# Kernel optimization log

Measured on AMD Instinct MI355X. Metric: run time of the kernel, lower is better.

## Reference

```python
"""Hybrid streaming-encoder trunk: DEPTH layers of a macaron hybrid block.

Each layer (pre-RMSNorm, plain residual adds):
  x = x + 1/2 * SwiGLU_1(RMSNorm(x))
  h = RMSNorm(x); z = h @ w_in   (single combined projection, columns partitioned)
     head group A (16 channel blocks, width 1024): Griffin recurrent branch
        gelu(gate) * RG-LRU(causal depthwise conv4(x_branch))
     head group B (8 heads x 128, width 1024): chunked attention, chunk 64,
        each chunk attends to itself + previous 8 chunks (gathered 9-chunk band),
        learned per-head relative-position bias on clipped distance
     y = concat(RMSNorm_A(yA), RMSNorm_B(yB)) @ w_out ; x = x + y
  x = x + 1/2 * SwiGLU_2(RMSNorm(x))
Final RMSNorm.

Input x: (BATCH, SEQ, D_MODEL) float32. Output: (BATCH, SEQ, D_MODEL).
Per-layer parameters are stacked along a leading DEPTH axis.
"""
import jax, jax.numpy as jnp
from jax import lax
import numpy as np

D_MODEL = 2048
BATCH = 16
SEQ = 2048
DEPTH = 2

CHUNK = 64
LEFT_CHUNKS = 8
BAND_CHUNKS = LEFT_CHUNKS + 1
D_MIX = D_MODEL
D_LRU = D_MIX // 2
LRU_HEADS = 16
LRU_BLOCK = D_LRU // LRU_HEADS
CONV_WIDTH = 4
LRU_C = 8.0
D_ATT = D_MIX - D_LRU
ATT_HEADS = 8
HEAD_DIM = D_ATT // ATT_HEADS
MAX_REL = 128
N_REL = 2 * MAX_REL + 1
D_FF = 5632
D_IN = 2 * D_LRU + 3 * D_ATT
EPS = 1e-6
NEG_INF = -1e30


def rmsnorm(x, g):
    xf = x.astype(jnp.float32)
    y = xf * lax.rsqrt(jnp.mean(xf * xf, axis=-1, keepdims=True) + EPS)
    return (y * g.astype(jnp.float32)).astype(x.dtype)


def swiglu(h, w_gate, w_up, w_down):
    return (jax.nn.silu(h @ w_gate) * (h @ w_up)) @ w_down


def causal_dwconv(x, w, b):
    s = x.shape[1]
    xp = jnp.pad(x, ((0, 0), (CONV_WIDTH - 1, 0), (0, 0)))
    y = b
    for k in range(CONV_WIDTH):
        y = y + xp[:, k:k + s] * w[k]
    return y


def block_diag_linear(x, w, b):
    bsz, s, _ = x.shape
    xh = x.reshape(bsz, s, LRU_HEADS, LRU_BLOCK)
    return jnp.einsum('bshi,hij->bshj', xh, w).reshape(bsz, s, D_LRU) + b


def _lin_rec_combine(e1, e2):
    a1, b1 = e1
    a2, b2 = e2
    return a1 * a2, a2 * b1 + b2


def rg_lru(x, w_a, b_a, w_x, b_x, lam):
    r = jax.nn.sigmoid(block_diag_linear(x, w_a, b_a)).astype(jnp.float32)
    i = jax.nn.sigmoid(block_diag_linear(x, w_x, b_x)).astype(jnp.float32)
    log_a = -LRU_C * r * jax.nn.softplus(-lam.astype(jnp.float32))
    a = jnp.exp(log_a)
    mult = jnp.sqrt(-jnp.expm1(2.0 * log_a))
    u = mult * i * x.astype(jnp.float32)
    _, h = lax.associative_scan(_lin_rec_combine, (a, u), axis=1)
    return h.astype(x.dtype)


def chunk_attention(q, k, v, rel_table):
    bsz, s, _ = q.shape
    nc = s // CHUNK
    q = q.reshape(bsz, nc, CHUNK, ATT_HEADS, HEAD_DIM)
    k = k.reshape(bsz, nc, CHUNK, ATT_HEADS, HEAD_DIM)
    v = v.reshape(bsz, nc, CHUNK, ATT_HEADS, HEAD_DIM)
    pad = ((0, 0), (LEFT_CHUNKS, 0), (0, 0), (0, 0), (0, 0))
    kp = jnp.pad(k, pad)
    vp = jnp.pad(v, pad)
    band_idx = np.arange(nc)[:, None] + np.arange(BAND_CHUNKS)[None, :]
    nk = BAND_CHUNKS * CHUNK
    kb = kp[:, band_idx].reshape(bsz, nc, nk, ATT_HEADS, HEAD_DIM)
    vb = vp[:, band_idx].reshape(bsz, nc, nk, ATT_HEADS, HEAD_DIM)
    scores = jnp.einsum('bcqhd,bckhd->bhcqk', q, kb).astype(jnp.float32) * (HEAD_DIM ** -0.5)
    key_off = (np.arange(BAND_CHUNKS)[:, None] * CHUNK - LEFT_CHUNKS * CHUNK
               + np.arange(CHUNK)[None, :]).reshape(-1)
    rel = key_off[None, :] - np.arange(CHUNK)[:, None]
    rel_idx = np.clip(rel, -MAX_REL, MAX_REL) + MAX_REL
    bias = rel_table[:, rel_idx].astype(jnp.float32)
    valid = (np.arange(nc)[:, None] - LEFT_CHUNKS + np.arange(BAND_CHUNKS)[None, :]) >= 0
    valid = np.repeat(valid, CHUNK, axis=1)
    scores = scores + bias[None, :, None]
    scores = jnp.where(valid[None, None, :, None, :], scores, NEG_INF)
    p = jax.nn.softmax(scores, axis=-1).astype(v.dtype)
    o = jnp.einsum('bhcqk,bckhd->bcqhd', p, vb)
    return o.reshape(bsz, s, D_ATT)


def setup_inputs(seed: int = 0) -> dict:
    key = jax.random.key(seed)
    ks = jax.random.split(key, 24)
    f32 = jnp.float32

    def nrm(k, shape, fan_in):
        return jax.random.normal(k, shape, f32) * (fan_in ** -0.5)

    def gain(k, shape):
        return 1.0 + 0.02 * jax.random.normal(k, shape, f32)

    u = jax.random.uniform(ks[13], (DEPTH, D_LRU), f32, 0.9, 0.999)
    sig = u ** (1.0 / LRU_C)
    lam = jnp.log(sig) - jnp.log1p(-sig)
    return {
        "x": jax.random.normal(ks[0], (BATCH, SEQ, D_MODEL), f32),
        "ffn1_norm": gain(ks[1], (DEPTH, D_MODEL)),
        "ffn1_w_gate": nrm(ks[2], (DEPTH, D_MODEL, D_FF), D_MODEL),
        "ffn1_w_up": nrm(ks[3], (DEPTH, D_MODEL, D_FF), D_MODEL),
        "ffn1_w_down": nrm(ks[4], (DEPTH, D_FF, D_MODEL), D_FF),
        "mix_norm": gain(ks[5], (DEPTH, D_MODEL)),
        "w_in": nrm(ks[6], (DEPTH, D_MODEL, D_IN), D_MODEL),
        "conv_w": nrm(ks[7], (DEPTH, CONV_WIDTH, D_LRU), CONV_WIDTH),
        "conv_b": 0.01 * jax.random.normal(ks[8], (DEPTH, D_LRU), f32),
        "lru_gate_a_w": nrm(ks[9], (DEPTH, LRU_HEADS, LRU_BLOCK, LRU_BLOCK), LRU_BLOCK),
        "lru_gate_a_b": 0.01 * jax.random.normal(ks[10], (DEPTH, D_LRU), f32),
        "lru_gate_x_w": nrm(ks[11], (DEPTH, LRU_HEADS, LRU_BLOCK, LRU_BLOCK), LRU_BLOCK),
        "lru_gate_x_b": 0.01 * jax.random.normal(ks[12], (DEPTH, D_LRU), f32),
        "lru_lambda": lam,
        "rel_bias": 0.1 * jax.random.normal(ks[14], (DEPTH, ATT_HEADS, N_REL), f32),
        "lru_out_norm": gain(ks[15], (DEPTH, D_LRU)),
        "att_out_norm": gain(ks[16], (DEPTH, D_ATT)),
        "w_out": nrm(ks[17], (DEPTH, D_MIX, D_MODEL), D_MIX),
        "ffn2_norm": gain(ks[18], (DEPTH, D_MODEL)),
        "ffn2_w_gate": nrm(ks[19], (DEPTH, D_MODEL, D_FF), D_MODEL),
        "ffn2_w_up": nrm(ks[20], (DEPTH, D_MODEL, D_FF), D_MODEL),
        "ffn2_w_down": nrm(ks[21], (DEPTH, D_FF, D_MODEL), D_FF),
        "final_norm": gain(ks[22], (D_MODEL,)),
    }


def reference(x, ffn1_norm, ffn1_w_gate, ffn1_w_up, ffn1_w_down, mix_norm, w_in,
              conv_w, conv_b, lru_gate_a_w, lru_gate_a_b, lru_gate_x_w, lru_gate_x_b,
              lru_lambda, rel_bias, lru_out_norm, att_out_norm, w_out,
              ffn2_norm, ffn2_w_gate, ffn2_w_up, ffn2_w_down, final_norm):
    splits = [D_LRU, 2 * D_LRU, 2 * D_LRU + D_ATT, 2 * D_LRU + 2 * D_ATT]
    for l in range(DEPTH):
        h = rmsnorm(x, ffn1_norm[l])
        x = x + 0.5 * swiglu(h, ffn1_w_gate[l], ffn1_w_up[l], ffn1_w_down[l])
        h = rmsnorm(x, mix_norm[l])
        z = h @ w_in[l]
        xl, gl, q, k, v = jnp.split(z, splits, axis=-1)
        xl = causal_dwconv(xl, conv_w[l], conv_b[l])
        y_lru = rg_lru(xl, lru_gate_a_w[l], lru_gate_a_b[l], lru_gate_x_w[l],
                       lru_gate_x_b[l], lru_lambda[l]) * jax.nn.gelu(gl)
        y_att = chunk_attention(q, k, v, rel_bias[l])
        y = jnp.concatenate([rmsnorm(y_lru, lru_out_norm[l]),
                             rmsnorm(y_att, att_out_norm[l])], axis=-1)
        x = x + y @ w_out[l]
        h = rmsnorm(x, ffn2_norm[l])
        x = x + 0.5 * swiglu(h, ffn2_w_gate[l], ffn2_w_up[l], ffn2_w_down[l])
    return rmsnorm(x, final_norm)
```

## Files before the change

### kernel.hip

```cpp
#include <hip/hip_runtime.h>
#include <hip/hip_cooperative_groups.h>
#include <cstdio>
#include <cstdint>
namespace cg = cooperative_groups;

#define LAS __attribute__((address_space(3)))
#define LAUNDER(v) asm volatile("" : "+v"(v))
typedef unsigned short bf16_t;
typedef short bf16x8 __attribute__((ext_vector_type(8)));
typedef float f32x4 __attribute__((ext_vector_type(4)));
typedef float f32x2 __attribute__((ext_vector_type(2)));
typedef unsigned u32x4 __attribute__((ext_vector_type(4)));
typedef unsigned u32x2 __attribute__((ext_vector_type(2)));

constexpr int NB = 16, SEQ = 2048, M = NB * SEQ, D = 2048, FF = 5632, DIN = 5120, DL = 1024, NH = 8, HD = 128, NREL = 257, DEPTH = 2;
constexpr int ZLD = 3072;
constexpr float EPS = 1e-6f;
constexpr float LOG2E = 1.4426950408889634f;

constexpr size_t MiB = 1u << 20;
constexpr size_t SZ_WGU = (size_t)2 * FF * D * 2, SZ_WD = (size_t)D * FF * 2, SZ_WIN = (size_t)DIN * D * 2, SZ_WOUT = (size_t)D * D * 2;
constexpr size_t OFF_WGU1 = 0, OFF_WD1 = OFF_WGU1 + SZ_WGU, OFF_WIN = OFF_WD1 + SZ_WD, OFF_WOUT = OFF_WIN + SZ_WIN, OFF_WGU2 = OFF_WOUT + SZ_WOUT, OFF_WD2 = OFF_WGU2 + SZ_WGU;
constexpr size_t LAYER_W = OFF_WD2 + SZ_WD;
static_assert(LAYER_W == 160 * MiB, "weights per layer");
// ... 336 lines not shown
            for (int b = 0; b < 2; ++b)
#pragma unroll
                for (int m = 0; m < 4; ++m)
#pragma unroll
                    for (int n = 0; n < 2; ++n) acc[a][b][m][n] = (f32x4){0.f, 0.f, 0.f, 0.f};
        cur = nxt; cA = nA; cB = nB; ++ui;
        if constexpr (ALIGN_EPI) { if (wr == 1) PG8_BAR; }
    }
    PG8_WAIT_V(0);
    if constexpr (!ALIGN_EPI) { if (wr == 0) PG8_BAR; }
    PG8_BAR;
#undef PG8_SA
#undef PG8_SB
#undef PG8_STAGE
#undef PG8_LDA
#undef PG8_LDB
#undef PG8_MMA
#undef PG8_WAIT_V
#undef PG8_WAIT_L
#undef PG8_BAR
#undef PG8_SCHED
}
}

#define LDS_WAIT() asm volatile("s_waitcnt lgkmcnt(0)" ::: "memory")

__device__ __forceinline__ float wave_sum(float v) {
#pragma unroll
    for (int o = 1; o < 64; o <<= 1) v += __shfl_xor(v, o);
    return v;
}

__device__ __forceinline__ void p0_transpose_item(const float* W, const float* gain, int K, int N, bf16_t* WT, int ilv, LAS float* scr, int item, int lane, const float* gain2 = nullptr) {
    const int nblk = N / 32, kb = item / nblk, nb = item % nblk, k0 = 64 * kb, n0 = 32 * nb;
#pragma unroll 8
    for (int i = 0; i < 32; ++i) { const int kk = 2 * i + (lane >> 5); scr[kk * 33 + (lane & 31)] = W[(size_t)(k0 + kk) * N + n0 + (lane & 31)]; }
    LDS_WAIT(); asm volatile("" ::: "memory");
    const int c = lane & 7;
    f32x4 g0 = (f32x4){1.f, 1.f, 1.f, 1.f}, g1 = g0;
    if (gain) { const float* gp = (gain2 && k0 >= 1024) ? gain2 + (k0 - 1024) : gain + k0; g0 = *(const f32x4*)(gp + 8 * c); g1 = *(const f32x4*)(gp + 8 * c + 4); }
#pragma unroll
    for (int j = 0; j < 4; ++j) { const int n = (lane >> 3) + 8 * j; const LAS float* s = scr + (8 * c) * 33 + n;
        u32x4 o; o.x = cvt_pk_bf16(s[0 * 33] * g0.x, s[1 * 33] * g0.y); o.y = cvt_pk_bf16(s[2 * 33] * g0.z, s[3 * 33] * g0.w); o.z = cvt_pk_bf16(s[4 * 33] * g1.x, s[5 * 33] * g1.y); o.w = cvt_pk_bf16(s[6 * 33] * g1.z, s[7 * 33] * g1.w);
        const int nn = n0 + n; const int row = ilv < 0 ? nn : ((nn >> 7) * 256 + (nn & 127) + ilv);
        *(u32x4*)(WT + (size_t)row * K + k0 + 8 * c) = o; }
    LDS_WAIT(); asm volatile("" ::: "memory");
}

__device__ __forceinline__ void rms_rows_bf16(const float* x, const float* g, bf16_t* out, int gw, int NGW, int lane) {
    LAUNDER(lane);
    f32x4 gv[8];
#pragma unroll
    for (int j = 0; j < 8; ++j) gv[j] = *(const f32x4*)(g + 4 * lane + 256 * j);
    for (int m = gw; m < M; m += NGW) {
        const f32x4* xr = (const f32x4*)(x + (size_t)m * D) + lane; f32x4 v[8]; float s = 0.f;
#pragma unroll
        for (int j = 0; j < 8; ++j) { v[j] = xr[64 * j]; s += (v[j].x * v[j].x + v[j].y * v[j].y) + (v[j].z * v[j].z + v[j].w * v[j].w); }
        const float rstd = 1.0f / sqrtf(wave_sum(s) * (1.0f / D) + EPS);
        u32x2* o8 = (u32x2*)(out + (size_t)m * D) + lane;
#pragma unroll
        for (int j = 0; j < 8; ++j) { const f32x4 o = v[j] * rstd * gv[j]; u32x2 w; w.x = cvt_pk_bf16(o.x, o.y); w.y = cvt_pk_bf16(o.z, o.w); o8[64 * j] = w; }
    }
}
__device__ __forceinline__ void cast_rows_bf16(const float* x, bf16_t* out, float* ssq, int gw, int NGW, int lane) {
    LAUNDER(lane);
    for (int m = gw; m < M; m += NGW) {
        const f32x4* xr = (const f32x4*)(x + (size_t)m * D) + lane; f32x4 v[8]; float s = 0.f;
#pragma unroll
        for (int j = 0; j < 8; ++j) { v[j] = xr[64 * j]; s += (v[j].x * v[j].x + v[j].y * v[j].y) + (v[j].z * v[j].z + v[j].w * v[j].w); }
        s = wave_sum(s);
        if (lane == 0) { f32x4* pp = (f32x4*)(ssq + (size_t)m * 8); pp[0] = (f32x4){s, 0.f, 0.f, 0.f}; pp[1] = (f32x4){0.f, 0.f, 0.f, 0.f}; }
        u32x2* o8 = (u32x2*)(out + (size_t)m * D) + lane;
#pragma unroll
        for (int j = 0; j < 8; ++j) { u32x2 w; w.x = cvt_pk_bf16(v[j].x, v[j].y); w.y = cvt_pk_bf16(v[j].z, v[j].w); o8[64 * j] = w; }
    }
}
__device__ __forceinline__ void rms_rows_f32_inplace(float* x, const float* g, int gw, int NGW, int lane) {
    LAUNDER(lane);
    f32x4 gv[8];
#pragma unroll
    for (int j = 0; j < 8; ++j) gv[j] = *(const f32x4*)(g + 4 * lane + 256 * j);
    for (int m = gw; m < M; m += NGW) {
        f32x4* xr = (f32x4*)(x + (size_t)m * D) + lane; f32x4 v[8]; float s = 0.f;
#pragma unroll
        for (int j = 0; j < 8; ++j) { v[j] = xr[64 * j]; s += (v[j].x * v[j].x + v[j].y * v[j].y) + (v[j].z * v[j].z + v[j].w * v[j].w); }
        const float rstd = 1.0f / sqrtf(wave_sum(s) * (1.0f / D) + EPS);
#pragma unroll
        for (int j = 0; j < 8; ++j) xr[64 * j] = v[j] * rstd * gv[j];
    }
}
__device__ __forceinline__ void rms_rows_bf16_to_f32(const bf16_t* x, const float* g, float* out, int gw, int NGW, int lane) {
    LAUNDER(lane);
    f32x4 gv[4][2];
#pragma unroll
    for (int j = 0; j < 4; ++j) { const float* gp = g + 512 * j + 8 * lane; gv[j][0] = *(const f32x4*)gp; gv[j][1] = *(const f32x4*)(gp + 4); }
    for (int m = gw; m < M; m += NGW) {
        const u32x4* xr = (const u32x4*)(x + (size_t)m * D) + lane; u32x4 raw[4]; float s = 0.f;
#pragma unroll
        for (int j = 0; j < 4; ++j) raw[j] = xr[64 * j];
        float v[4][8];
#pragma unroll
        for (int j = 0; j < 4; ++j) {
            v[j][0] = bf_lo(raw[j].x); v[j][1] = bf_hi(raw[j].x); v[j][2] = bf_lo(raw[j].y); v[j][3] = bf_hi(raw[j].y);
            v[j][4] = bf_lo(raw[j].z); v[j][5] = bf_hi(raw[j].z); v[j][6] = bf_lo(raw[j].w); v[j][7] = bf_hi(raw[j].w);
#pragma unroll
            for (int e = 0; e < 8; ++e) s += v[j][e] * v[j][e];
        }
        const float rstd = 1.0f / sqrtf(wave_sum(s) * (1.0f / D) + EPS);
        f32x4* orow = (f32x4*)(out + (size_t)m * D + 8 * lane);
#pragma unroll
        for (int j = 0; j < 4; ++j) {
            orow[128 * j] = (f32x4){v[j][0] * rstd * gv[j][0].x, v[j][1] * rstd * gv[j][0].y, v[j][2] * rstd * gv[j][0].z, v[j][3] * rstd * gv[j][0].w};
            orow[128 * j + 1] = (f32x4){v[j][4] * rstd * gv[j][1].x, v[j][5] * rstd * gv[j][1].y, v[j][6] * rstd * gv[j][1].z, v[j][7] * rstd * gv[j][1].w};
        }
    }
}
__device__ __forceinline__ void ynorm_rows(bf16_t* y, const float* g_lru, const float* g_att, int gw, int NGW, int lane) {
    LAUNDER(lane);
    f32x4 gv[4][2];
#pragma unroll
    for (int j = 0; j < 4; ++j) { const float* gp = (j < 2 ? g_lru + 512 * j : g_att + 512 * (j - 2)) + 8 * lane; gv[j][0] = *(const f32x4*)gp; gv[j][1] = *(const f32x4*)(gp + 4); }
    for (int m = gw; m < M; m += NGW) {
        u32x4* yr = (u32x4*)(y + (size_t)m * D) + lane; u32x4 raw[4]; float s0 = 0.f, s1 = 0.f;
#pragma unroll
        for (int j = 0; j < 4; ++j) raw[j] = yr[64 * j];
        float v[4][8];
#pragma unroll
        for (int j = 0; j < 4; ++j) {
            v[j][0] = bf_lo(raw[j].x); v[j][1] = bf_hi(raw[j].x); v[j][2] = bf_lo(raw[j].y); v[j][3] = bf_hi(raw[j].y);
            v[j][4] = bf_lo(raw[j].z); v[j][5] = bf_hi(raw[j].z); v[j][6] = bf_lo(raw[j].w); v[j][7] = bf_hi(raw[j].w);
            float s = 0.f;
#pragma unroll
            for (int e = 0; e < 8; ++e) s += v[j][e] * v[j][e];
            if (j < 2) s0 += s; else s1 += s;
        }
        const float r0 = 1.0f / sqrtf(wave_sum(s0) * (1.0f / 1024.f) + EPS), r1 = 1.0f / sqrtf(wave_sum(s1) * (1.0f / 1024.f) + EPS);
#pragma unroll
        for (int j = 0; j < 4; ++j) { const float r = j < 2 ? r0 : r1; u32x4 w;
            w.x = cvt_pk_bf16(v[j][0] * r * gv[j][0].x, v[j][1] * r * gv[j][0].y); w.y = cvt_pk_bf16(v[j][2] * r * gv[j][0].z, v[j][3] * r * gv[j][0].w);
            w.z = cvt_pk_bf16(v[j][4] * r * gv[j][1].x, v[j][5] * r * gv[j][1].y); w.w = cvt_pk_bf16(v[j][6] * r * gv[j][1].z, v[j][7] * r * gv[j][1].w);
            yr[64 * j] = w; }
    }
}

constexpr int LM_BIAS = 0;
constexpr int LM_CW = 8448;
constexpr int LM_CB = 9472;
constexpr int LM_P = 10240;
constexpr int LM_H = 18432;
__device__ __forceinline__ void lru_unit(LAS unsigned char* lds, const bf16_t* zm, bf16_t* yraw, float* yp, const float* conv_w, const float* conv_b, const float* wa, const float* ba,
                                         const float* wx, const float* bx, const float* lam, int b, int hb, int tid) {
    LAUNDER(tid);
    const int lane = tid & 63, w = tid >> 6, fr = lane & 15, fq = lane >> 4;
    LAS float* cwL = (LAS float*)(lds + LM_CW); LAS float* cbL = (LAS float*)(lds + LM_CB); LAS float* PL = (LAS float*)(lds + LM_P); LAS float* HL = (LAS float*)(lds + LM_H);
    if (tid < 256) cwL[tid] = conv_w[(tid >> 6) * DL + hb * 64 + (tid & 63)];
    else if (tid < 320) cbL[tid - 256] = conv_b[hb * 64 + tid - 256];
    bf16x8 WA[4][2], WX[4][2];
#pragma unroll
    for (int nt = 0; nt < 4; ++nt)
#pragma unroll
        for (int ks = 0; ks < 2; ++ks) {
            const float* pa = wa + ((size_t)hb * 64 + ks * 32 + 8 * fq) * 64 + nt * 16 + fr; const float* px = wx + ((size_t)hb * 64 + ks * 32 + 8 * fq) * 64 + nt * 16 + fr;
            u32x4 ua, ux;
            ua.x = cvt_pk_bf16(pa[0 * 64], pa[1 * 64]); ua.y = cvt_pk_bf16(pa[2 * 64], pa[3 * 64]); ua.z = cvt_pk_bf16(pa[4 * 64], pa[5 * 64]); ua.w = cvt_pk_bf16(pa[6 * 64], pa[7 * 64]);
            ux.x = cvt_pk_bf16(px[0 * 64], px[1 * 64]); ux.y = cvt_pk_bf16(px[2 * 64], px[3 * 64]); ux.z = cvt_pk_bf16(px[4 * 64], px[5 * 64]); ux.w = cvt_pk_bf16(px[6 * 64], px[7 * 64]);
            WA[nt][ks] = __builtin_bit_cast(bf16x8, ua); WX[nt][ks] = __builtin_bit_cast(bf16x8, ux);
        }
    bf16x8 ID[2];
#pragma unroll
    for (int p = 0; p < 2; ++p)
#pragma unroll
        for (int e = 0; e < 8; ++e) ID[p][e] = (8 * fq + e == 16 * p + fr) ? (short)0x3F80 : (short)0;
    float pba[4], pbx[4], pcl[4];
#pragma unroll
    for (int nt = 0; nt < 4; ++nt) { const int c = hb * 64 + nt * 16 + fr; pba[nt] = ba[c]; pbx[nt] = bx[c]; pcl[nt] = -8.0f * log1pf(expf(-lam[c])); }
    __syncthreads();
    float hst[4], pst[4];
    const bf16_t* zb = zm + (size_t)b * SEQ * ZLD + hb * 64;
    const int tbaseA = 256 * w + (fr >> 2) * 64 + (fr & 3);
    const int tbaseD = 256 * w + fq * 64;
#pragma unroll 1
    for (int pass = 0; pass < 2; ++pass) {
        if (pass == 0) {
#pragma unroll
            for (int nt = 0; nt < 4; ++nt) { hst[nt] = 0.f; pst[nt] = 1.f; }
        }
        u32x4 XR[2][4], GR[2];
        {
            const int tA = tbaseA;
#pragma unroll
            for (int ks = 0; ks < 2; ++ks) {
                const int ch0 = ks * 32 + 8 * fq;
#pragma unroll
                for (int tap = 0; tap < 4; ++tap) { const int t = tA - 3 + tap; const int tt = t >= 0 ? t : 0; XR[ks][tap] = *(const u32x4*)(zb + (size_t)tt * ZLD + ch0); }
                GR[ks] = *(const u32x4*)(zb + (size_t)tA * ZLD + 1024 + ch0);
            }
        }
#pragma unroll 1
        for (int i = 0; i < 16; ++i) {
            const int tA = tbaseA + i * 4;
            const int tN = tbaseA + (i < 15 ? i + 1 : i) * 4;
            u32x4 XN[2][4], GN[2];
#pragma unroll
            for (int ks = 0; ks < 2; ++ks) {
                const int ch0 = ks * 32 + 8 * fq;
#pragma unroll
                for (int tap = 0; tap < 4; ++tap) { const int t = tN - 3 + tap; const int tt = t >= 0 ? t : 0; XN[ks][tap] = *(const u32x4*)(zb + (size_t)tt * ZLD + ch0); }
                GN[ks] = *(const u32x4*)(zb + (size_t)tN * ZLD + 1024 + ch0);
            }
            bf16x8 XC[2], GL[2];
#pragma unroll
            for (int ks = 0; ks < 2; ++ks) {
                const int ch0 = ks * 32 + 8 * fq;
                const f32x4 c0 = *(const LAS f32x4*)(cbL + ch0), c1 = *(const LAS f32x4*)(cbL + ch0 + 4);
                float a8[8] = {c0.x, c0.y, c0.z, c0.w, c1.x, c1.y, c1.z, c1.w};
#pragma unroll
                for (int tap = 0; tap < 4; ++tap) {
                    const bool ok = (tA - 3 + tap) >= 0;
                    u32x4 xr = XR[ks][tap];
                    if (!ok) xr = (u32x4){0u, 0u, 0u, 0u};
                    const f32x4 w0 = *(const LAS f32x4*)(cwL + tap * 64 + ch0), w1 = *(const LAS f32x4*)(cwL + tap * 64 + ch0 + 4);
                    a8[0] += w0.x * bf_lo(xr.x); a8[1] += w0.y * bf_hi(xr.x); a8[2] += w0.z * bf_lo(xr.y); a8[3] += w0.w * bf_hi(xr.y);
                    a8[4] += w1.x * bf_lo(xr.z); a8[5] += w1.y * bf_hi(xr.z); a8[6] += w1.z * bf_lo(xr.w); a8[7] += w1.w * bf_hi(xr.w);
                }
                u32x4 pk; pk.x = cvt_pk_bf16(a8[0], a8[1]); pk.y = cvt_pk_bf16(a8[2], a8[3]); pk.z = cvt_pk_bf16(a8[4], a8[5]); pk.w = cvt_pk_bf16(a8[6], a8[7]);
                XC[ks] = __builtin_bit_cast(bf16x8, pk);
                GL[ks] = __builtin_bit_cast(bf16x8, GR[ks]);
            }
            float psq[4] = {0.f, 0.f, 0.f, 0.f};
#pragma unroll
            for (int nt = 0; nt < 4; ++nt) {
                f32x4 ga = (f32x4){0.f, 0.f, 0.f, 0.f}, gx = ga, xo = ga, go = ga;
#pragma unroll
                for (int ks = 0; ks < 2; ++ks) { ga = __builtin_amdgcn_mfma_f32_16x16x32_bf16(XC[ks], WA[nt][ks], ga, 0, 0, 0); gx = __builtin_amdgcn_mfma_f32_16x16x32_bf16(XC[ks], WX[nt][ks], gx, 0, 0, 0); }
                xo = __builtin_amdgcn_mfma_f32_16x16x32_bf16(XC[nt >> 1], ID[nt & 1], xo, 0, 0, 0);
                if (pass) go = __builtin_amdgcn_mfma_f32_16x16x32_bf16(GL[nt >> 1], ID[nt & 1], go, 0, 0, 0);
#pragma unroll
                for (int j = 0; j < 4; ++j) {
                    const float r = sigmoidf_(ga[j] + pba[nt]), ig = sigmoidf_(gx[j] + pbx[nt]);
                    const float la = pcl[nt] * r;
                    const float a = fast_exp2(la * LOG2E);
                    const float x2 = 2.0f * la;
                    float ome = -x2 * (1.0f + x2 * 0.5f * (1.0f + x2 * (1.0f / 3.0f)));
                    if (x2 < -0.03f) ome = 1.0f - a * a;
                    const float u = sqrtf(ome) * ig * xo[j];
                    hst[nt] = a * hst[nt] + u;
                    if (pass == 0) pst[nt] *= a;
                    else {
                        const float gv = go[j];
                        const float gel = gv * sigmoidf_(1.5957691216057308f * (gv + 0.044715f * gv * gv * gv));
                        const float ov = hst[nt] * gel; psq[j] += ov * ov;
                        const unsigned o = cvt_pk_bf16(ov, 0.f);
                        yraw[(size_t)(b * SEQ + tbaseD + i * 4 + j) * D + hb * 64 + nt * 16 + fr] = (bf16_t)(o & 0xffffu);
                    }
                }
            }
            if (pass) {
#pragma unroll
                for (int j = 0; j < 4; ++j) { float q = psq[j]; q += __shfl_xor(q, 1); q += __shfl_xor(q, 2); q += __shfl_xor(q, 4); q += __shfl_xor(q, 8);
                    if (fr == 0) yp[(size_t)(b * SEQ + tbaseD + i * 4 + j) * 24 + hb] = q; }
            }
#pragma unroll
            for (int ks = 0; ks < 2; ++ks) {
#pragma unroll
                for (int tap = 0; tap < 4; ++tap) XR[ks][tap] = XN[ks][tap];
                GR[ks] = GN[ks];
            }
        }
        if (pass == 0) {
            const int seg = 4 * w + fq;
#pragma unroll
            for (int nt = 0; nt < 4; ++nt) { PL[seg * 64 + nt * 16 + fr] = pst[nt]; HL[seg * 64 + nt * 16 + fr] = hst[nt]; }
            __syncthreads();
#pragma unroll
            for (int nt = 0; nt < 4; ++nt) hst[nt] = 0.f;
            for (int s2 = 0; s2 < seg; ++s2) {
#pragma unroll
                for (int nt = 0; nt < 4; ++nt) hst[nt] = PL[s2 * 64 + nt * 16 + fr] * hst[nt] + HL[s2 * 64 + nt * 16 + fr];
            }
        }
    }
    __syncthreads();
}

constexpr int LM_ATT = 32768;
#define ATT_COMPUTE(FAR) do { \
        bf16x8 Kf[2][4], Vf[8]; \
        _Pragma("unroll") for (int t = 0; t < 2; ++t) _Pragma("unroll") for (int ks = 0; ks < 4; ++ks) Kf[t][ks] = *(const LAS bf16x8*)(sb + (t * 4 + ks) * 1024 + foff); \
        _Pragma("unroll") for (int dt = 0; dt < 8; ++dt) Vf[dt] = *(const LAS bf16x8*)(sb + 8192 + dt * 1024 + foff); \
        f32x4 St[2][2]; \
        _Pragma("unroll") for (int t = 0; t < 2; ++t) _Pragma("unroll") for (int qt = 0; qt < 2; ++qt) { f32x4 s_ = (f32x4){0.f, 0.f, 0.f, 0.f}; \
            _Pragma("unroll") for (int ks = 0; ks < 4; ++ks) s_ = __builtin_amdgcn_mfma_f32_16x16x32_bf16(Kf[t][ks], Q[qt][ks], s_, 0, 0, 0); \
            St[t][qt] = s_; } \
        bf16x8 Pf[2]; \
        _Pragma("unroll") for (int qt = 0; qt < 2; ++qt) { \
            const int qpos = c * 64 + qh * 32 + qt * 16 + fr; \
            float sv[8]; float bm = -1e30f; \
            _Pragma("unroll") for (int t = 0; t < 2; ++t) _Pragma("unroll") for (int j = 0; j < 4; ++j) { float bv_; \
                if (FAR) bv_ = bias0; else { int rel = k0 + 8 * fq + 4 * t + j - qpos; rel = rel < -128 ? -128 : (rel > 128 ? 128 : rel); bv_ = bias[rel + 128]; } \
                const float s_ = St[t][qt][j] * SC + bv_; sv[t * 4 + j] = s_; bm = fmaxf(bm, s_); } \
            bm = fmaxf(bm, __shfl_xor(bm, 16)); bm = fmaxf(bm, __shfl_xor(bm, 32)); \
            const float mn = fmaxf(mrun[qt], bm); const float alpha = fast_exp2(mrun[qt] - mn); mrun[qt] = mn; \
            float ps = 0.f; \
            _Pragma("unroll") for (int e = 0; e < 8; ++e) { sv[e] = fast_exp2(sv[e] - mn); ps += sv[e]; } \
            lrun[qt] = lrun[qt] * alpha + ps; \
            _Pragma("unroll") for (int dt = 0; dt < 8; ++dt) O[dt][qt] = O[dt][qt] * alpha; \
            u32x4 pk; pk.x = cvt_pk_bf16(sv[0], sv[1]); pk.y = cvt_pk_bf16(sv[2], sv[3]); pk.z = cvt_pk_bf16(sv[4], sv[5]); pk.w = cvt_pk_bf16(sv[6], sv[7]); \
            Pf[qt] = __builtin_bit_cast(bf16x8, pk); } \
        _Pragma("unroll") for (int dt = 0; dt < 8; ++dt) _Pragma("unroll") for (int qt = 0; qt < 2; ++qt) O[dt][qt] = __builtin_amdgcn_mfma_f32_16x16x32_bf16(Vf[dt], Pf[qt], O[dt][qt], 0, 0, 0); \
    } while (0)
__device__ __forceinline__ void attn_block(LAS unsigned char* lds, const bf16_t* zm, const bf16_t* Kh, const bf16_t* Vt, bf16_t* yraw, float* yp, const LAS float* biasAll, int b, int h, int g, int tid) {
    LAUNDER(tid);
    const int lane = tid & 63, wave = tid >> 6, fr = lane & 15, fq = lane >> 4;
    const int c = 4 * g + (wave >> 1), qh = wave & 1;
    const LAS float* bias = biasAll + h * NREL;
    const float bias0 = bias[0];
    const float SC = 0.08838834764831845f * LOG2E;
    bf16x8 Q[2][4];
#pragma unroll
    for (int qt = 0; qt < 2; ++qt) { const size_t tok = (size_t)b * SEQ + c * 64 + qh * 32 + qt * 16 + fr;
#pragma unroll
        for (int ks = 0; ks < 4; ++ks) Q[qt][ks] = *(const bf16x8*)(zm + tok * ZLD + 2048 + h * HD + ks * 32 + 8 * fq); }
    f32x4 O[8][2];
#pragma unroll
    for (int dt = 0; dt < 8; ++dt)
#pragma unroll
        for (int qt = 0; qt < 2; ++qt) O[dt][qt] = (f32x4){0.f, 0.f, 0.f, 0.f};
    float mrun[2] = {-1e30f, -1e30f}, lrun[2] = {0.f, 0.f};
    const int lo = g >= 2 ? 4 * g - 8 : 0, nsteps = (4 * g + 4 - lo) * 2;
    const int kr = tid >> 4, c16 = tid & 15;
    const int krho = ((kr >> 3) << 2) | (kr & 3);
    const int kst = ((((kr >> 2) & 1) * 4 + (c16 >> 2)) * 1024) + ((krho * 64 + (c16 & 3) * 16) ^ (krho >= 8 ? 32 : 0));
    const bf16_t* kg = Kh + ((size_t)(b * NH + h) * SEQ + kr) * HD + 8 * c16;
    const int vd = tid >> 2, vq = tid & 3;
    const int vst = 8192 + (vd >> 4) * 1024 + (((vd & 15) * 64 + vq * 16) ^ ((vd & 15) >= 8 ? 32 : 0));
    const bf16_t* vg = Vt + ((size_t)(b * NH + h) * HD + vd) * SEQ + 8 * vq;
    const int foff = (fr * 64 + fq * 16) ^ (fr >= 8 ? 32 : 0);
    LAS unsigned char* st = lds + LM_ATT;
    { const int k0 = lo * 64; const u32x4 kv = *(const u32x4*)(kg + (size_t)k0 * HD); const u32x4 vv = *(const u32x4*)(vg + k0);
      *(LAS u32x4*)(st + kst) = kv; *(LAS u32x4*)(st + vst) = vv; }
    __syncthreads();
#pragma unroll 1
    for (int s = 0; s < nsteps; ++s) {
        const int kc = lo + (s >> 1), k0 = kc * 64 + (s & 1) * 32;
        const int sn = s + 1 < nsteps ? s + 1 : s;
        const int k0n = (lo + (sn >> 1)) * 64 + (sn & 1) * 32;
        const u32x4 kv = *(const u32x4*)(kg + (size_t)k0n * HD); const u32x4 vv = *(const u32x4*)(vg + k0n);
        const LAS unsigned char* sb = st + (s & 1) * 16384;
        if (kc >= c - 8 && kc <= c) {
            if (kc <= c - 3) ATT_COMPUTE(true); else ATT_COMPUTE(false);
        }
        LAS unsigned char* nb = st + ((s + 1) & 1) * 16384;
        *(LAS u32x4*)(nb + kst) = kv; *(LAS u32x4*)(nb + vst) = vv;
        __syncthreads();
    }
#pragma unroll
    for (int qt = 0; qt < 2; ++qt) {
        float l = lrun[qt]; l += __shfl_xor(l, 16); l += __shfl_xor(l, 32);
        const float inv = 1.0f / l;
        bf16_t* op = yraw + ((size_t)b * SEQ + c * 64 + qh * 32 + qt * 16 + fr) * D + 1024 + h * HD + 4 * fq;
        float q = 0.f;
#pragma unroll
        for (int dt = 0; dt < 8; ++dt) { const f32x4 o = O[dt][qt] * inv; u32x2 w; w.x = cvt_pk_bf16(o.x, o.y); w.y = cvt_pk_bf16(o.z, o.w); *(u32x2*)(op + dt * 16) = w; q += (o.x * o.x + o.y * o.y) + (o.z * o.z + o.w * o.w); }
        q += __shfl_xor(q, 16); q += __shfl_xor(q, 32);
        if (fq == 0) yp[((size_t)b * SEQ + c * 64 + qh * 32 + qt * 16 + fr) * 24 + 16 + h] = q;
    }
}
#undef ATT_COMPUTE

#define XB_TMO      128
#define XB_XCNT(j)  (256  + 64 * (j))
#define XB_XSUB(j)  (1280 + 64 * (j))
#define XB_XGEN(j)  (2304 + 64 * (j))
#define XB_TOP      3328
#define XB_TOPGEN   3392
#define XCD_BAR_WORDS 3456
#define XB_SPIN_CAP (1u << 18)
__device__ __forceinline__ unsigned xb_ld(unsigned* p)              { return __hip_atomic_load(p, __ATOMIC_RELAXED, __HIP_MEMORY_SCOPE_AGENT); }
__device__ __forceinline__ unsigned xb_add(unsigned* p, unsigned v) { return __hip_atomic_fetch_add(p, v, __ATOMIC_RELAXED, __HIP_MEMORY_SCOPE_AGENT); }
__device__ __forceinline__ unsigned xb_xcc_id() { return (unsigned)__builtin_amdgcn_s_getreg((3 << 11) | 20) & 0xFu; }
#define XB_SPIN(cond, bar) do { unsigned _sp = 0; while (cond) { __builtin_amdgcn_s_sleep(1); \
    if ((++_sp & 255u) == 0u) { if (xb_ld(&(bar)[XB_TMO])) break; if (_sp > XB_SPIN_CAP) { atomicAdd(&(bar)[XB_TMO], 1u); break; } } } } while (0)
struct XcdBarrier { unsigned* bar; unsigned x; volatile LAS unsigned* st; };
__device__ __forceinline__ XcdBarrier xcd_barrier_post(unsigned* bar, volatile LAS unsigned* st) {
    XcdBarrier b; b.bar = bar; b.x = xb_xcc_id(); b.st = st;
    if (threadIdx.x == 0) (void)xb_add(&bar[XB_XCNT(b.x)], 1u);
    return b;
}
__device__ __forceinline__ void xcd_barrier_complete(unsigned* bar, unsigned x, unsigned& nloc, unsigned& nx) {
    const unsigned G = gridDim.x * gridDim.y * gridDim.z;
    unsigned sum, cnt, mine, sp = 0u;
    for (;;) {
        sum = 0u; cnt = 0u; mine = 0u;
#pragma unroll
        for (unsigned j = 0; j < 16; ++j) { const unsigned c = xb_ld(&bar[XB_XCNT(j)]); sum += c; cnt += (c > 0u) ? 1u : 0u; mine = (j == x) ? c : mine; }
        if (sum == G) break;
        __builtin_amdgcn_s_sleep(1);
        if ((++sp & 255u) == 0u) { if (xb_ld(&bar[XB_TMO])) break; if (sp > XB_SPIN_CAP) { atomicAdd(&bar[XB_TMO], 1u); break; } }
    }
    nloc = mine > 0u ? mine : 1u; nx = cnt > 0u ? cnt : 1u;
}
__device__ __forceinline__ void xcd_barrier(const XcdBarrier& b) {
    asm volatile("s_waitcnt vmcnt(0)" ::: "memory");
    __syncthreads();
    if (threadIdx.x == 0) {
        unsigned* bar = b.bar;
        __builtin_amdgcn_s_waitcnt(0);
        unsigned nloc = b.st[0], nx = b.st[1];
        if (nloc == 0u) { xcd_barrier_complete(bar, b.x, nloc, nx); b.st[0] = nloc; b.st[1] = nx; }
        const unsigned old = xb_add(&bar[XB_XSUB(b.x)], 1u);
        const unsigned gen = old / nloc;
        if (old + 1u == (gen + 1u) * nloc) {
            __builtin_amdgcn_fence(__ATOMIC_RELEASE, "agent");
            asm volatile("s_waitcnt vmcnt(0)" ::: "memory");
            const unsigned og = xb_add(&bar[XB_TOP], 1u);
            const unsigned tg = og / nx;
            if (og + 1u == (tg + 1u) * nx) xb_add(&bar[XB_TOPGEN], 1u);
            else XB_SPIN(xb_ld(&bar[XB_TOPGEN]) == tg, bar);
            __builtin_amdgcn_fence(__ATOMIC_ACQUIRE, "agent");
            xb_add(&bar[XB_XGEN(b.x)], 1u);
            asm volatile("s_waitcnt vmcnt(0)" ::: "memory");
        } else {
            XB_SPIN(xb_ld(&bar[XB_XGEN(b.x)]) == gen, bar);
            __builtin_amdgcn_fence(__ATOMIC_ACQUIRE, "agent");
            asm volatile("s_waitcnt vmcnt(0)" ::: "memory");
        }
    }
    __syncthreads();
}

struct Args { const float* in[23]; float* out; unsigned char* ws; int pad0, pad1; };

// ... 121 lines not shown
```

Measured before the change: 10.21 ms.

## Replace two-pass RG-LRU segment scan with single-pass hierarchical parallel scan

The LRU unit used to run the whole sequence twice: a first pass computed per-segment decay products and states, then after a serial carry combine it recomputed gates and outputs in a second pass. The new code makes one pass over 128-timestep super-chunks. Each one does an in-register 4-step scan, a cross-lane shuffle scan over 16-row groups, and a cross-wave combine through double-buffered LDS totals, carrying the state between super-chunks. This removes the duplicate global loads and MFMA/gate work of the second pass, at the cost of one block barrier per super-chunk and more registers held live.

```diff
diff --git a/kernel.hip b/kernel.hip
--- a/kernel.hip
+++ b/kernel.hip
@@ -512,7 +512,7 @@
                                          const float* wx, const float* bx, const float* lam, int b, int hb, int tid) {
     LAUNDER(tid);
     const int lane = tid & 63, w = tid >> 6, fr = lane & 15, fq = lane >> 4;
-    LAS float* cwL = (LAS float*)(lds + LM_CW); LAS float* cbL = (LAS float*)(lds + LM_CB); LAS float* PL = (LAS float*)(lds + LM_P); LAS float* HL = (LAS float*)(lds + LM_H);
+    LAS float* cwL = (LAS float*)(lds + LM_CW); LAS float* cbL = (LAS float*)(lds + LM_CB);
     if (tid < 256) cwL[tid] = conv_w[(tid >> 6) * DL + hb * 64 + (tid & 63)];
     else if (tid < 320) cbL[tid - 256] = conv_b[hb * 64 + tid - 256];
     bf16x8 WA[4][2], WX[4][2];
@@ -535,109 +535,104 @@
 #pragma unroll
     for (int nt = 0; nt < 4; ++nt) { const int c = hb * 64 + nt * 16 + fr; pba[nt] = ba[c]; pbx[nt] = bx[c]; pcl[nt] = -8.0f * log1pf(expf(-lam[c])); }
     __syncthreads();
-    float hst[4], pst[4];
+    float hin[4] = {0.f, 0.f, 0.f, 0.f};
     const bf16_t* zb = zm + (size_t)b * SEQ * ZLD + hb * 64;
-    const int tbaseA = 256 * w + (fr >> 2) * 64 + (fr & 3);
-    const int tbaseD = 256 * w + fq * 64;
+    LAS f32x2* TOT = (LAS f32x2*)(lds + LM_P);
+    u32x4 XR[2][4], GR[2];
+    {
+        const int tA = 16 * w + fr;
+#pragma unroll
+        for (int ks = 0; ks < 2; ++ks) {
+            const int ch0 = ks * 32 + 8 * fq;
+#pragma unroll
+            for (int tap = 0; tap < 4; ++tap) { const int t = tA - 3 + tap; const int tt = t >= 0 ? t : 0; XR[ks][tap] = *(const u32x4*)(zb + (size_t)tt * ZLD + ch0); }
+            GR[ks] = *(const u32x4*)(zb + (size_t)tA * ZLD + 1024 + ch0);
+        }
+    }
 #pragma unroll 1
-    for (int pass = 0; pass < 2; ++pass) {
-        if (pass == 0) {
-#pragma unroll
-            for (int nt = 0; nt < 4; ++nt) { hst[nt] = 0.f; pst[nt] = 1.f; }
-        }
-        u32x4 XR[2][4], GR[2];
-        {
-            const int tA = tbaseA;
-#pragma unroll
-            for (int ks = 0; ks < 2; ++ks) {
-                const int ch0 = ks * 32 + 8 * fq;
-#pragma unroll
-                for (int tap = 0; tap < 4; ++tap) { const int t = tA - 3 + tap; const int tt = t >= 0 ? t : 0; XR[ks][tap] = *(const u32x4*)(zb + (size_t)tt * ZLD + ch0); }
-                GR[ks] = *(const u32x4*)(zb + (size_t)tA * ZLD + 1024 + ch0);
-            }
-        }
-#pragma unroll 1
-        for (int i = 0; i < 16; ++i) {
-            const int tA = tbaseA + i * 4;
-            const int tN = tbaseA + (i < 15 ? i + 1 : i) * 4;
-            u32x4 XN[2][4], GN[2];
-#pragma unroll
-            for (int ks = 0; ks < 2; ++ks) {
-                const int ch0 = ks * 32 + 8 * fq;
-#pragma unroll
-                for (int tap = 0; tap < 4; ++tap) { const int t = tN - 3 + tap; const int tt = t >= 0 ? t : 0; XN[ks][tap] = *(const u32x4*)(zb + (size_t)tt * ZLD + ch0); }
-                GN[ks] = *(const u32x4*)(zb + (size_t)tN * ZLD + 1024 + ch0);
-            }
-            bf16x8 XC[2], GL[2];
-#pragma unroll
-            for (int ks = 0; ks < 2; ++ks) {
-                const int ch0 = ks * 32 + 8 * fq;
-                const f32x4 c0 = *(const LAS f32x4*)(cbL + ch0), c1 = *(const LAS f32x4*)(cbL + ch0 + 4);
-                float a8[8] = {c0.x, c0.y, c0.z, c0.w, c1.x, c1.y, c1.z, c1.w};
-#pragma unroll
-                for (int tap = 0; tap < 4; ++tap) {
-                    const bool ok = (tA - 3 + tap) >= 0;
-                    u32x4 xr = XR[ks][tap];
-                    if (!ok) xr = (u32x4){0u, 0u, 0u, 0u};
-                    const f32x4 w0 = *(const LAS f32x4*)(cwL + tap * 64 + ch0), w1 = *(const LAS f32x4*)(cwL + tap * 64 + ch0 + 4);
-                    a8[0] += w0.x * bf_lo(xr.x); a8[1] += w0.y * bf_hi(xr.x); a8[2] += w0.z * bf_lo(xr.y); a8[3] += w0.w * bf_hi(xr.y);
-                    a8[4] += w1.x * bf_lo(xr.z); a8[5] += w1.y * bf_hi(xr.z); a8[6] += w1.z * bf_lo(xr.w); a8[7] += w1.w * bf_hi(xr.w);
-                }
-                u32x4 pk; pk.x = cvt_pk_bf16(a8[0], a8[1]); pk.y = cvt_pk_bf16(a8[2], a8[3]); pk.z = cvt_pk_bf16(a8[4], a8[5]); pk.w = cvt_pk_bf16(a8[6], a8[7]);
-                XC[ks] = __builtin_bit_cast(bf16x8, pk);
-                GL[ks] = __builtin_bit_cast(bf16x8, GR[ks]);
-            }
-            float psq[4] = {0.f, 0.f, 0.f, 0.f};
-#pragma unroll
-            for (int nt = 0; nt < 4; ++nt) {
-                f32x4 ga = (f32x4){0.f, 0.f, 0.f, 0.f}, gx = ga, xo = ga, go = ga;
-#pragma unroll
-                for (int ks = 0; ks < 2; ++ks) { ga = __builtin_amdgcn_mfma_f32_16x16x32_bf16(XC[ks], WA[nt][ks], ga, 0, 0, 0); gx = __builtin_amdgcn_mfma_f32_16x16x32_bf16(XC[ks], WX[nt][ks], gx, 0, 0, 0); }
-                xo = __builtin_amdgcn_mfma_f32_16x16x32_bf16(XC[nt >> 1], ID[nt & 1], xo, 0, 0, 0);
-                if (pass) go = __builtin_amdgcn_mfma_f32_16x16x32_bf16(GL[nt >> 1], ID[nt & 1], go, 0, 0, 0);
-#pragma unroll
-                for (int j = 0; j < 4; ++j) {
-                    const float r = sigmoidf_(ga[j] + pba[nt]), ig = sigmoidf_(gx[j] + pbx[nt]);
-                    const float la = pcl[nt] * r;
-                    const float a = fast_exp2(la * LOG2E);
-                    const float x2 = 2.0f * la;
-                    float ome = -x2 * (1.0f + x2 * 0.5f * (1.0f + x2 * (1.0f / 3.0f)));
-                    if (x2 < -0.03f) ome = 1.0f - a * a;
-                    const float u = sqrtf(ome) * ig * xo[j];
-                    hst[nt] = a * hst[nt] + u;
-                    if (pass == 0) pst[nt] *= a;
-                    else {
-                        const float gv = go[j];
-                        const float gel = gv * sigmoidf_(1.5957691216057308f * (gv + 0.044715f * gv * gv * gv));
-                        const float ov = hst[nt] * gel; psq[j] += ov * ov;
-                        const unsigned o = cvt_pk_bf16(ov, 0.f);
-                        yraw[(size_t)(b * SEQ + tbaseD + i * 4 + j) * D + hb * 64 + nt * 16 + fr] = (bf16_t)(o & 0xffffu);
-                    }
-                }
-            }
-            if (pass) {
-#pragma unroll
-                for (int j = 0; j < 4; ++j) { float q = psq[j]; q += __shfl_xor(q, 1); q += __shfl_xor(q, 2); q += __shfl_xor(q, 4); q += __shfl_xor(q, 8);
-                    if (fr == 0) yp[(size_t)(b * SEQ + tbaseD + i * 4 + j) * 24 + hb] = q; }
-            }
-#pragma unroll
-            for (int ks = 0; ks < 2; ++ks) {
-#pragma unroll
-                for (int tap = 0; tap < 4; ++tap) XR[ks][tap] = XN[ks][tap];
-                GR[ks] = GN[ks];
-            }
-        }
-        if (pass == 0) {
-            const int seg = 4 * w + fq;
-#pragma unroll
-            for (int nt = 0; nt < 4; ++nt) { PL[seg * 64 + nt * 16 + fr] = pst[nt]; HL[seg * 64 + nt * 16 + fr] = hst[nt]; }
-            __syncthreads();
-#pragma unroll
-            for (int nt = 0; nt < 4; ++nt) hst[nt] = 0.f;
-            for (int s2 = 0; s2 < seg; ++s2) {
-#pragma unroll
-                for (int nt = 0; nt < 4; ++nt) hst[nt] = PL[s2 * 64 + nt * 16 + fr] * hst[nt] + HL[s2 * 64 + nt * 16 + fr];
-            }
+    for (int sc = 0; sc < 16; ++sc) {
+        const int tA = sc * 128 + 16 * w + fr;
+        const int tN = sc < 15 ? tA + 128 : tA;
+        u32x4 XN[2][4], GN[2];
+#pragma unroll
+        for (int ks = 0; ks < 2; ++ks) {
+            const int ch0 = ks * 32 + 8 * fq;
+#pragma unroll
+            for (int tap = 0; tap < 4; ++tap) XN[ks][tap] = *(const u32x4*)(zb + (size_t)(tN - 3 + tap) * ZLD + ch0);
+            GN[ks] = *(const u32x4*)(zb + (size_t)tN * ZLD + 1024 + ch0);
+        }
+        bf16x8 XC[2], GL[2];
+#pragma unroll
+        for (int ks = 0; ks < 2; ++ks) {
+            const int ch0 = ks * 32 + 8 * fq;
+            const f32x4 c0 = *(const LAS f32x4*)(cbL + ch0), c1 = *(const LAS f32x4*)(cbL + ch0 + 4);
+            float a8[8] = {c0.x, c0.y, c0.z, c0.w, c1.x, c1.y, c1.z, c1.w};
+#pragma unroll
+            for (int tap = 0; tap < 4; ++tap) {
+                const bool ok = (tA - 3 + tap) >= 0;
+                u32x4 xr = XR[ks][tap];
+                if (!ok) xr = (u32x4){0u, 0u, 0u, 0u};
+                const f32x4 w0 = *(const LAS f32x4*)(cwL + tap * 64 + ch0), w1 = *(const LAS f32x4*)(cwL + tap * 64 + ch0 + 4);
+                a8[0] += w0.x * bf_lo(xr.x); a8[1] += w0.y * bf_hi(xr.x); a8[2] += w0.z * bf_lo(xr.y); a8[3] += w0.w * bf_hi(xr.y);
+                a8[4] += w1.x * bf_lo(xr.z); a8[5] += w1.y * bf_hi(xr.z); a8[6] += w1.z * bf_lo(xr.w); a8[7] += w1.w * bf_hi(xr.w);
+            }
+            u32x4 pk; pk.x = cvt_pk_bf16(a8[0], a8[1]); pk.y = cvt_pk_bf16(a8[2], a8[3]); pk.z = cvt_pk_bf16(a8[4], a8[5]); pk.w = cvt_pk_bf16(a8[6], a8[7]);
+            XC[ks] = __builtin_bit_cast(bf16x8, pk);
+            GL[ks] = __builtin_bit_cast(bf16x8, GR[ks]);
+        }
+        float hl[4][4], pc[4][4], gel[4][4], PE[4], HE[4];
+        LAS f32x2* totw = TOT + ((sc & 1) * 8 + w) * 64;
+#pragma unroll
+        for (int nt = 0; nt < 4; ++nt) {
+            f32x4 ga = (f32x4){0.f, 0.f, 0.f, 0.f}, gx = ga, xo = ga, go = ga;
+#pragma unroll
+            for (int ks = 0; ks < 2; ++ks) { ga = __builtin_amdgcn_mfma_f32_16x16x32_bf16(XC[ks], WA[nt][ks], ga, 0, 0, 0); gx = __builtin_amdgcn_mfma_f32_16x16x32_bf16(XC[ks], WX[nt][ks], gx, 0, 0, 0); }
+            xo = __builtin_amdgcn_mfma_f32_16x16x32_bf16(XC[nt >> 1], ID[nt & 1], xo, 0, 0, 0);
+            go = __builtin_amdgcn_mfma_f32_16x16x32_bf16(GL[nt >> 1], ID[nt & 1], go, 0, 0, 0);
+#pragma unroll
+            for (int j = 0; j < 4; ++j) {
+                const float r = sigmoidf_(ga[j] + pba[nt]), ig = sigmoidf_(gx[j] + pbx[nt]);
+                const float la = pcl[nt] * r;
+                const float a = fast_exp2(la * LOG2E);
+                const float x2 = 2.0f * la;
+                float ome = -x2 * (1.0f + x2 * 0.5f * (1.0f + x2 * (1.0f / 3.0f)));
+                if (x2 < -0.03f) ome = 1.0f - a * a;
+                const float u = sqrtf(ome) * ig * xo[j];
+                if (j == 0) { hl[nt][0] = u; pc[nt][0] = a; }
+                else { hl[nt][j] = a * hl[nt][j - 1] + u; pc[nt][j] = pc[nt][j - 1] * a; }
+                const float gv = go[j];
+                gel[nt][j] = gv * sigmoidf_(1.5957691216057308f * (gv + 0.044715f * gv * gv * gv));
+            }
+            float P = pc[nt][3], H = hl[nt][3];
+            { const float Pp = __shfl_up(P, 16), Hp = __shfl_up(H, 16); if (fq >= 1) { H = P * Hp + H; P = P * Pp; } }
+            { const float Pp = __shfl_up(P, 32), Hp = __shfl_up(H, 32); if (fq >= 2) { H = P * Hp + H; P = P * Pp; } }
+            { float Pe = __shfl_up(P, 16), He = __shfl_up(H, 16); if (fq == 0) { Pe = 1.0f; He = 0.0f; } PE[nt] = Pe; HE[nt] = He; }
+            if (fq == 3) totw[nt * 16 + fr] = (f32x2){P, H};
+        }
+        __syncthreads();
+        float psq[4] = {0.f, 0.f, 0.f, 0.f};
+#pragma unroll
+        for (int nt = 0; nt < 4; ++nt) {
+            float hrun = hin[nt], hws = hin[nt];
+#pragma unroll
+            for (int w2 = 0; w2 < 8; ++w2) { const f32x2 t2 = TOT[((sc & 1) * 8 + w2) * 64 + nt * 16 + fr]; hrun = t2.x * hrun + t2.y; if (w2 + 1 == w) hws = hrun; }
+            hin[nt] = hrun;
+            const float hs = PE[nt] * hws + HE[nt];
+#pragma unroll
+            for (int j = 0; j < 4; ++j) {
+                const float ov = (hl[nt][j] + pc[nt][j] * hs) * gel[nt][j]; psq[j] += ov * ov;
+                const unsigned o = cvt_pk_bf16(ov, 0.f);
+                yraw[(size_t)(b * SEQ + sc * 128 + 16 * w + 4 * fq + j) * D + hb * 64 + nt * 16 + fr] = (bf16_t)(o & 0xffffu);
+            }
+        }
+#pragma unroll
+        for (int j = 0; j < 4; ++j) { float q = psq[j]; q += __shfl_xor(q, 1); q += __shfl_xor(q, 2); q += __shfl_xor(q, 4); q += __shfl_xor(q, 8);
+            if (fr == 0) yp[(size_t)(b * SEQ + sc * 128 + 16 * w + 4 * fq + j) * 24 + hb] = q; }
+#pragma unroll
+        for (int ks = 0; ks < 2; ++ks) {
+#pragma unroll
+            for (int tap = 0; tap < 4; ++tap) XR[ks][tap] = XN[ks][tap];
+            GR[ks] = GN[ks];
         }
     }
     __syncthreads();
```

Result: no change. 10.09 ms (-1.2%).
